# Optimization experiments

Measured on AMD Instinct MI355X. Metric: run time of the kernel, lower is better.

Reference implementation:

```python
import math
import jax, jax.numpy as jnp
from jax import lax
import numpy as np

D_MODEL = 1024
BATCH = 4
SEQ = 4096
DEPTH = 2

BRANCH_WIDTH = D_MODEL // 2
N_BRANCHES = 3
EPS = 1e-6

A_HEADS = 4
A_DK = BRANCH_WIDTH // A_HEADS
A_DV = BRANCH_WIDTH // A_HEADS
A_CHUNK = 64

B_HEADS = 4
B_DK = BRANCH_WIDTH // B_HEADS
B_DV = BRANCH_WIDTH // B_HEADS
B_CONV = 4
B_CONV_CH = B_HEADS * (2 * B_DK + B_DV)
B_CHUNK = 64

C_Q_HEADS = 8
C_KV_HEADS = 2
C_GROUP = C_Q_HEADS // C_KV_HEADS
C_HEAD_DIM = BRANCH_WIDTH // C_Q_HEADS
WINDOW = 128
C_BLOCK = 128
N_BUCKETS = 32
MAX_DISTANCE = 128

IN_WIDTHS = (
    A_HEADS * A_DK, A_HEADS * A_DK, A_HEADS * A_DV, A_HEADS * A_DV,
    B_CONV_CH, B_HEADS * B_DV, B_HEADS, B_HEADS,
    C_Q_HEADS * C_HEAD_DIM, C_KV_HEADS * C_HEAD_DIM,
    C_KV_HEADS * C_HEAD_DIM, C_Q_HEADS * C_HEAD_DIM,
    N_BRANCHES * D_MODEL,
)
N_IN = sum(IN_WIDTHS)


F32 = jnp.float32


def _rmsnorm(x, w):
    x32 = x.astype(F32)
    y = x32 * lax.rsqrt(jnp.mean(x32 * x32, axis=-1, keepdims=True) + EPS)
    return (y * w.astype(F32)).astype(x.dtype)


def _gated_rmsnorm(o, gate, w):
    y = o * lax.rsqrt(jnp.mean(o * o, axis=-1, keepdims=True) + EPS) * w.astype(F32)
    return y * jax.nn.silu(gate)


def _l2norm(t):
    return t * lax.rsqrt(jnp.sum(t * t, axis=-1, keepdims=True) + EPS)


def _causal_conv(x, w):
    return lax.conv_general_dilated(
        x, w[:, None, :].astype(x.dtype), window_strides=(1,), padding=[(B_CONV - 1, 0)],
        dimension_numbers=('NWC', 'WIO', 'NWC'), feature_group_count=x.shape[-1])


def _t5_bucket(dist):
    max_exact = N_BUCKETS // 2
    d_f = jnp.maximum(dist, 1).astype(F32)
    large = max_exact + (jnp.log(d_f / max_exact) / math.log(MAX_DISTANCE / max_exact)
                         * (N_BUCKETS - max_exact)).astype(jnp.int32)
    large = jnp.minimum(large, N_BUCKETS - 1)
    return jnp.where(dist < max_exact, dist, large)


def _band_dist():
    i = jnp.arange(C_BLOCK)[:, None]
    j = jnp.arange(2 * C_BLOCK)[None, :]
    return i + C_BLOCK - j


def _band_bias(rel_bias):
    bucket = _t5_bucket(jnp.maximum(_band_dist(), 0))
    bias = rel_bias.astype(F32)[bucket]
    return bias.transpose(2, 0, 1).reshape(C_KV_HEADS, C_GROUP, C_BLOCK, 2 * C_BLOCK)


def _hgrn2_branch(q, f, i, g, lb, norm_w):
    Bn, S, _ = q.shape
    n = S // A_CHUNK
    q = jax.nn.silu(q.astype(F32))
    z = f.astype(F32)
    log_f = jnp.logaddexp(jnp.log(lb), jnp.log1p(-lb) + jax.nn.log_sigmoid(z))
    k = (1.0 - lb) * jax.nn.sigmoid(-z)

    def chunks(t, d):
        return t.reshape(Bn, n, A_CHUNK, A_HEADS, d).transpose(1, 0, 3, 2, 4)

    qc, kc, gc = chunks(q, A_DK), chunks(k, A_DK), chunks(log_f, A_DK)
    vc = chunks(i.astype(F32), A_DV)
    causal = jnp.tril(jnp.ones((A_CHUNK, A_CHUNK), dtype=bool))[:, :, None]

    def step(state, inp):
        qb, kb, vb, gb = inp
        b = jnp.cumsum(gb, axis=2)
        diff = b[:, :, :, None, :] - b[:, :, None, :, :]
        decay = jnp.exp(jnp.where(causal, diff, -jnp.inf))
        scores = jnp.einsum('bhtk,bhsk,bhtsk->bhts', qb, kb, decay)
        o = (jnp.einsum('bhts,bhsv->bhtv', scores, vb)
             + jnp.einsum('bhtk,bhkv->bhtv', qb * jnp.exp(b), state))
        b_end = b[:, :, -1:, :]
        state = (state * jnp.exp(b_end[:, :, 0, :, None])
                 + jnp.einsum('bhsk,bhsv->bhkv', kb * jnp.exp(b_end - b), vb))
        return state, o

    state0 = jnp.zeros((Bn, A_HEADS, A_DK, A_DV), F32)
    _, o = lax.scan(step, state0, (qc, kc, vc, gc))
    o = o.transpose(1, 0, 3, 2, 4).reshape(Bn, S, A_HEADS, A_DV)
    gate = g.astype(F32).reshape(Bn, S, A_HEADS, A_DV)
    return _gated_rmsnorm(o, gate, norm_w).reshape(Bn, S, A_HEADS * A_DV)


def _gated_deltanet_branch(qkv, z, beta_logit, a_logit, conv_w, a_log, dt_bias, norm_w):
    Bn, S, _ = qkv.shape
    n = S // B_CHUNK
    C = B_CHUNK
    qkv = jax.nn.silu(_causal_conv(qkv, conv_w)).astype(F32)
    q, k, v = jnp.split(qkv, [B_HEADS * B_DK, 2 * B_HEADS * B_DK], axis=-1)
    q = _l2norm(q.reshape(Bn, S, B_HEADS, B_DK)) * (B_DK ** -0.5)
    k = _l2norm(k.reshape(Bn, S, B_HEADS, B_DK))
    v = v.reshape(Bn, S, B_HEADS, B_DV)
    beta = jax.nn.sigmoid(beta_logit.astype(F32))
    g = -jnp.exp(a_log.astype(F32)) * jax.nn.softplus(a_logit.astype(F32) + dt_bias.astype(F32))

    def chunks4(t):
        return t.reshape(Bn, n, C, B_HEADS, t.shape[-1]).transpose(1, 0, 3, 2, 4)

    def chunks3(t):
        return t.reshape(Bn, n, C, B_HEADS).transpose(1, 0, 3, 2)

    qc, kc, vc = chunks4(q), chunks4(k), chunks4(v)
    bc, gcum = chunks3(beta), jnp.cumsum(chunks3(g), axis=-1)
    incl = jnp.tril(jnp.ones((C, C), dtype=bool))
    strict = jnp.tril(jnp.ones((C, C), dtype=bool), k=-1)
    L = jnp.exp(jnp.where(incl, gcum[..., :, None] - gcum[..., None, :], -jnp.inf))
    kb = kc * bc[..., None]
    A = jnp.where(strict, jnp.einsum('nbhtd,nbhsd->nbhts', kb, kc) * L, 0.0)
    eye = jnp.eye(C, dtype=F32)
    T = lax.linalg.triangular_solve(eye + A, jnp.broadcast_to(eye, A.shape),
                                    left_side=True, lower=True, unit_diagonal=True)
    u = T @ (vc * bc[..., None])
    w = T @ (kb * jnp.exp(gcum)[..., None])
    qk = jnp.where(incl, jnp.einsum('nbhtd,nbhsd->nbhts', qc, kc) * L, 0.0)
    q_dec = qc * jnp.exp(gcum)[..., None]
    k_dec = kc * jnp.exp(gcum[..., -1:] - gcum)[..., None]
    g_end = jnp.exp(gcum[..., -1])

    def step(state, inp):
        qk_c, u_c, w_c, qd_c, kd_c, ge_c = inp
        v_new = u_c - jnp.einsum('bhtk,bhkv->bhtv', w_c, state)
        o = (jnp.einsum('bhtk,bhkv->bhtv', qd_c, state)
             + jnp.einsum('bhts,bhsv->bhtv', qk_c, v_new))
        state = state * ge_c[..., None, None] + jnp.einsum('bhsk,bhsv->bhkv', kd_c, v_new)
        return state, o

    state0 = jnp.zeros((Bn, B_HEADS, B_DK, B_DV), F32)
    _, o = lax.scan(step, state0, (qk, u, w, q_dec, k_dec, g_end))
    o = o.transpose(1, 0, 3, 2, 4).reshape(Bn, S, B_HEADS, B_DV)
    gate = z.astype(F32).reshape(Bn, S, B_HEADS, B_DV)
    return _gated_rmsnorm(o, gate, norm_w).reshape(Bn, S, B_HEADS * B_DV)


def _swa_sink_branch(q, k, v, g, sinks, bias_blk):
    Bn, S, _ = q.shape
    nb = S // C_BLOCK
    qb = q.astype(F32).reshape(Bn, nb, C_BLOCK, C_KV_HEADS, C_GROUP, C_HEAD_DIM)

    def band(t):
        t = t.astype(F32).reshape(Bn, S, C_KV_HEADS, C_HEAD_DIM)
        t = jnp.pad(t, ((0, 0), (C_BLOCK, 0), (0, 0), (0, 0)))
        t = t.reshape(Bn, nb + 1, C_BLOCK, C_KV_HEADS, C_HEAD_DIM)
        return jnp.concatenate([t[:, :-1], t[:, 1:]], axis=2)

    kb, vb = band(k), band(v)
    logits = jnp.einsum('bnqhgd,bnkhd->bnhgqk', qb, kb) * (C_HEAD_DIM ** -0.5) + bias_blk
    dist = _band_dist()
    key_pos = jnp.arange(nb)[:, None] * C_BLOCK + jnp.arange(2 * C_BLOCK)[None, :] - C_BLOCK
    mask = ((dist >= 0) & (dist < WINDOW))[None, :, :] & (key_pos >= 0)[:, None, :]
    logits = jnp.where(mask[None, :, None, None], logits, -jnp.inf)
    sink = jnp.broadcast_to(sinks.astype(F32).reshape(C_KV_HEADS, C_GROUP)[:, :, None, None],
                            logits.shape[:-1] + (1,))
    probs = jax.nn.softmax(jnp.concatenate([logits, sink], axis=-1), axis=-1)[..., :-1]
    o = jnp.einsum('bnhgqk,bnkhd->bnqhgd', probs, vb).reshape(Bn, S, C_Q_HEADS * C_HEAD_DIM)
    return o * jax.nn.silu(g.astype(F32))


def setup_inputs(seed: int = 0) -> dict:
    key = jax.random.key(seed)
    ks = jax.random.split(key, 15)
    nrm = jax.random.normal
    x = nrm(ks[0], (BATCH, SEQ, D_MODEL), F32)
    norm_w = 1.0 + 0.02 * nrm(ks[1], (DEPTH, D_MODEL), F32)
    w_in = nrm(ks[2], (DEPTH, D_MODEL, N_IN), F32) * (D_MODEL ** -0.5)
    conv_w = nrm(ks[3], (DEPTH, B_CONV, B_CONV_CH), F32) * (B_CONV ** -0.5)
    a_log = jnp.log(jax.random.uniform(ks[4], (DEPTH, B_HEADS), F32, 1.0, 16.0))
    dt = jnp.exp(jax.random.uniform(ks[5], (DEPTH, B_HEADS), F32, math.log(1e-3), math.log(0.1)))
    dt_bias = dt + jnp.log(-jnp.expm1(-dt))
    lb_param = 0.1 * nrm(ks[6], (DEPTH, A_HEADS * A_DK), F32)
    norm_a = 1.0 + 0.02 * nrm(ks[7], (DEPTH, A_DV), F32)
    norm_b = 1.0 + 0.02 * nrm(ks[8], (DEPTH, B_DV), F32)
    sinks = 0.5 * nrm(ks[9], (DEPTH, C_Q_HEADS), F32)
    rel_bias = 0.5 * nrm(ks[10], (N_BUCKETS, C_Q_HEADS), F32)
    w_branch = nrm(ks[11], (DEPTH, N_BRANCHES, BRANCH_WIDTH, D_MODEL), F32) * (BRANCH_WIDTH ** -0.5)
    w_out = nrm(ks[12], (DEPTH, D_MODEL, D_MODEL), F32) * (D_MODEL ** -0.5)
    final_norm = 1.0 + 0.02 * nrm(ks[13], (D_MODEL,), F32)
    return {'x': x, 'norm_w': norm_w, 'w_in': w_in, 'conv_w': conv_w, 'a_log': a_log,
            'dt_bias': dt_bias, 'lb_param': lb_param, 'norm_a': norm_a, 'norm_b': norm_b,
            'sinks': sinks, 'rel_bias': rel_bias, 'w_branch': w_branch, 'w_out': w_out,
            'final_norm': final_norm}


def reference(x, norm_w, w_in, conv_w, a_log, dt_bias, lb_param, norm_a, norm_b,
              sinks, rel_bias, w_branch, w_out, final_norm):
    Bn, S, _ = x.shape
    split_points = np.cumsum(IN_WIDTHS)[:-1].tolist()
    lb_all = jnp.cumsum(jax.nn.softmax(lb_param.astype(F32), axis=0), axis=0)
    lb_all = lb_all - lb_all[0:1]
    bias_blk = _band_bias(rel_bias)
    for l in range(DEPTH):
        h = _rmsnorm(x, norm_w[l])
        proj = h @ w_in[l]
        (a_q, a_f, a_i, a_g, b_qkv, b_z, b_beta, b_a,
         c_q, c_k, c_v, c_g, gate_logits) = jnp.split(proj, split_points, axis=-1)
        y_a = _hgrn2_branch(a_q, a_f, a_i, a_g, lb_all[l], norm_a[l])
        y_b = _gated_deltanet_branch(b_qkv, b_z, b_beta, b_a, conv_w[l], a_log[l],
                                     dt_bias[l], norm_b[l])
        y_c = _swa_sink_branch(c_q, c_k, c_v, c_g, sinks[l], bias_blk)
        ys = jnp.stack([y_a, y_b, y_c], axis=2).astype(x.dtype)
        lifted = jnp.einsum('bsnc,ncd->bsnd', ys, w_branch[l])
        gates = jax.nn.sigmoid(gate_logits.reshape(Bn, S, N_BRANCHES, D_MODEL))
        merged = jnp.sum(gates * lifted, axis=2)
        x = x + merged @ w_out[l]
    return _rmsnorm(x, final_norm)
```

## Files before the change

kernel.hip:

```cpp
#include <hip/hip_runtime.h>
#include <hip/hip_cooperative_groups.h>
#include <cstdio>
#include <cstdint>
namespace cg = cooperative_groups;

typedef unsigned short bf16_t;
typedef short bf16x8 __attribute__((ext_vector_type(8)));
typedef float f32x4 __attribute__((ext_vector_type(4)));
typedef float f32x2 __attribute__((ext_vector_type(2)));
typedef unsigned u32x4 __attribute__((ext_vector_type(4)));
typedef unsigned u32x2 __attribute__((ext_vector_type(2)));
typedef __bf16 bf16x2v __attribute__((ext_vector_type(2)));

constexpr int BATCH = 4, SEQ = 4096, M = BATCH * SEQ, D = 1024, DEPTH = 2;
constexpr int NORIG = 8456;
constexpr int NMIX = 5376;
constexpr int NGATE = 3072;
constexpr int NALL = NMIX + NGATE;
constexpr int LDP = NMIX;
constexpr int PC_AQ = 0, PC_AI = 1024, PC_AG = 1536, PC_BQKV = 2048, PC_BZ = 3584, PC_CQ = 4096, PC_CK = 4608, PC_CV = 4736, PC_CG = 4864;
constexpr float EPS = 1e-6f;
constexpr int NTHREADS = 512;
constexpr int LDS_BYTES = 155648;
#define DIAG_ZERO_C 0
// ... 302 lines not shown
#pragma unroll
                for (int e = 0; e < 8; ++e) { float v = 0.f; if (l == 1) { const int k = col0 + bj * 128 - 512 + e; v = 1.0f / (1.0f + __expf(lb_param[k] - lb_param[512 + k])); } lb[bj][e] = v; }
#pragma unroll
            for (int ai = 0; ai < 2; ++ai)
#pragma unroll
                for (int m = 0; m < 4; ++m) { float* rowp = AF + (size_t)(row0 + ai * 128 + m * 16) * 512 + (col0 - 512);
#pragma unroll
                    for (int bj = 0; bj < 2; ++bj) { const f32x4 v0 = acc[ai][bj][m][0], v1 = acc[ai][bj][m][1]; f32x4 o0, o1;
#pragma unroll
                        for (int e = 0; e < 4; ++e) { o0[e] = lb[bj][e] + (1.0f - lb[bj][e]) * sigmoidf_(v0[e]); o1[e] = lb[bj][4 + e] + (1.0f - lb[bj][4 + e]) * sigmoidf_(v1[e]); }
                        *(f32x4*)(rowp + bj * 128) = o0; *(f32x4*)(rowp + bj * 128 + 4) = o1; } }
        } else {
            const int act = pn < 2 ? 1 : ((pn == 16 || pn == 17) ? 2 : 0);
#pragma unroll
            for (int ai = 0; ai < 2; ++ai)
#pragma unroll
                for (int m = 0; m < 4; ++m) { bf16_t* rowp = P + (size_t)(row0 + ai * 128 + m * 16) * LDP + col0;
#pragma unroll
                    for (int bj = 0; bj < 2; ++bj) { f32x4 v0 = acc[ai][bj][m][0], v1 = acc[ai][bj][m][1];
                        if (act == 1) {
#pragma unroll
                            for (int e = 0; e < 4; ++e) { v0[e] = siluf_(v0[e]); v1[e] = siluf_(v1[e]); } }
                        else if (act == 2) { v0 = v0 * 0.125f; v1 = v1 * 0.125f; }
                        u32x4 w; w.x = pk2(v0[0], v0[1]); w.y = pk2(v0[2], v0[3]); w.z = pk2(v1[0], v1[1]); w.w = pk2(v1[2], v1[3]);
                        *(u32x4*)(rowp + bj * 128) = w;
                        if (pn >= 8 && pn < 14) { const int row = row0 + ai * 128 + m * 16, tc = row & 63;
                            if (tc >= 61) *(u32x4*)((bf16_t*)(ws + WS_HALO) + ((size_t)(row >> 6) * 3 + (tc - 61)) * 1536 + (col0 + bj * 128 - PC_BQKV)) = w; } } }
        }
        return false;
    }
};
struct EpiGates {
    static constexpr bool PERM = true;
    unsigned char* ws;
    __device__ __forceinline__ bool operator()(acc_t& acc, const pg8::Unit& u, int wr, int wc, int fr, int fq) const {
        const int row0 = u.pm * 256 + wr * 64 + fr, br = u.pn >> 2, d0 = (u.pn & 3) * 256 + wc * 32 + 8 * fq;
#pragma unroll
        for (int ai = 0; ai < 2; ++ai)
#pragma unroll
            for (int m = 0; m < 4; ++m) { bf16_t* rowp = gate_ptr(ws, br, (size_t)(row0 + ai * 128 + m * 16), d0);
#pragma unroll
                for (int bj = 0; bj < 2; ++bj) { const f32x4 v0 = acc[ai][bj][m][0], v1 = acc[ai][bj][m][1];
                    u32x4 w; w.x = pk2(sigmoidf_(v0[0]), sigmoidf_(v0[1])); w.y = pk2(sigmoidf_(v0[2]), sigmoidf_(v0[3])); w.z = pk2(sigmoidf_(v1[0]), sigmoidf_(v1[1])); w.w = pk2(sigmoidf_(v1[2]), sigmoidf_(v1[3]));
                    *(u32x4*)(rowp + bj * 128) = w; } }
        return false;
    }
};
struct EpiLift {
    static constexpr bool PERM = true;
    unsigned char* ws;
    __device__ __forceinline__ bool operator()(acc_t& acc, const pg8::Unit& u, int wr, int wc, int fr, int fq) const {
        bf16_t* MG = (bf16_t*)(ws + WS_HB);
        const int row0 = u.pm * 256 + wr * 64 + fr, d0 = u.pn * 256 + wc * 32 + 8 * fq, s = u.kb;
        u32x4 ga[2][2], gb[2][2];
        auto gload = [&](int g, int slot) { const size_t row = (size_t)(row0 + (g >> 2) * 128 + (g & 3) * 16);
#pragma unroll
            for (int bj = 0; bj < 2; ++bj) { ga[slot][bj] = *(const u32x4*)gate_ptr(ws, s, row, d0 + bj * 128); if (s < 2) gb[slot][bj] = *(const u32x4*)gate_ptr(ws, s + 1, row, d0 + bj * 128); } };
        gload(0, 0);
#pragma unroll
        for (int g = 0; g < 8; ++g) { const int ai = g >> 2, m = g & 3, slot = g & 1; const size_t row = (size_t)(row0 + ai * 128 + m * 16);
            if (g + 1 < 8) gload(g + 1, slot ^ 1);
#pragma unroll
            for (int bj = 0; bj < 2; ++bj) { const u32x4 a4 = ga[slot][bj];
                f32x4 fa = (f32x4){bf_lo(a4.x), bf_hi(a4.x), bf_lo(a4.y), bf_hi(a4.y)}, fb = (f32x4){bf_lo(a4.z), bf_hi(a4.z), bf_lo(a4.w), bf_hi(a4.w)};
                if (s < 2) { const u32x4 b4 = gb[slot][bj];
                    fa[0] *= __builtin_amdgcn_rcpf(fmaxf(bf_lo(b4.x), 1e-30f)); fa[1] *= __builtin_amdgcn_rcpf(fmaxf(bf_hi(b4.x), 1e-30f));
                    fa[2] *= __builtin_amdgcn_rcpf(fmaxf(bf_lo(b4.y), 1e-30f)); fa[3] *= __builtin_amdgcn_rcpf(fmaxf(bf_hi(b4.y), 1e-30f));
                    fb[0] *= __builtin_amdgcn_rcpf(fmaxf(bf_lo(b4.z), 1e-30f)); fb[1] *= __builtin_amdgcn_rcpf(fmaxf(bf_hi(b4.z), 1e-30f));
                    fb[2] *= __builtin_amdgcn_rcpf(fmaxf(bf_lo(b4.w), 1e-30f)); fb[3] *= __builtin_amdgcn_rcpf(fmaxf(bf_hi(b4.w), 1e-30f)); }
                const f32x4 v0 = acc[ai][bj][m][0] * fa, v1 = acc[ai][bj][m][1] * fb;
                acc[ai][bj][m][0] = v0; acc[ai][bj][m][1] = v1;
                if (s == 2) { u32x4 w; w.x = pk2(v0[0], v0[1]); w.y = pk2(v0[2], v0[3]); w.z = pk2(v1[0], v1[1]); w.w = pk2(v1[2], v1[3]);
                    *(u32x4*)(MG + row * D + d0 + bj * 128) = w; }
            }
        }
        return s < 2;
    }
};
struct EpiOut {
    static constexpr bool PERM = false;
    const float* xin; float* out;
    __device__ __forceinline__ bool operator()(acc_t& acc, const pg8::Unit& u, int wr, int wc, int fr, int fq) const {
        const int row0 = u.pm * 256 + wr * 64 + fr, col0 = u.pn * 256 + wc * 32 + 4 * fq;
#pragma unroll
        for (int ai = 0; ai < 2; ++ai)
#pragma unroll
            for (int m = 0; m < 4; ++m) { const size_t off = (size_t)(row0 + ai * 128 + m * 16) * D + col0;
#pragma unroll
                for (int bj = 0; bj < 2; ++bj)
#pragma unroll
                    for (int n = 0; n < 2; ++n) { const f32x4 xv = *(const f32x4*)(xin + off + bj * 128 + n * 16); *(f32x4*)(out + off + bj * 128 + n * 16) = xv + acc[ai][bj][m][n]; }
                asm volatile("" ::: "memory"); }
        return false;
    }
};
struct SegLift { static __device__ __forceinline__ int a(int s) { return PC_AG + (s >= 1 ? PC_BZ - PC_AG : 0) + (s >= 2 ? PC_CG - PC_BZ : 0); } static __device__ __forceinline__ int b(int s) { return s * 512; } };
__device__ __forceinline__ void phase_inproj(const Params& p, int l, unsigned char* lds) {
    pg8::Gemm g{(const bf16_t*)(p.ws + WS_HB), (const bf16_t*)(p.ws + WS_WIN), D, D, D};
    pg8::StaticOrder S; S.init(M, NMIX, (int)gridDim.x, bid_(), 1);
    EpiInproj E{p.ws, p.lb_param, l};
    pg8::gemm_phase<EpiInproj, pg8::StaticOrder, pg8::SegNone, true, true>((PG8_LAS unsigned char*)lds, g, S, E);
}
__device__ __forceinline__ void phase_gates(const Params& p, unsigned char* lds) {
    pg8::Gemm g{(const bf16_t*)(p.ws + WS_HB), (const bf16_t*)(p.ws + WS_WIN) + (size_t)NMIX * D, D, D, D};
    pg8::StaticOrder S; S.init(M, NGATE, (int)gridDim.x, bid_(), 1);
    EpiGates E{p.ws};
    pg8::gemm_phase<EpiGates, pg8::StaticOrder, pg8::SegNone, true, true>((PG8_LAS unsigned char*)lds, g, S, E);
}
__device__ __forceinline__ void phase_lift(const Params& p, unsigned char* lds) {
    pg8::Gemm g{(const bf16_t*)(p.ws + WS_P), (const bf16_t*)(p.ws + WS_WB), LDP, 1536, 512};
    pg8::StaticOrder S; S.init(M, D, (int)gridDim.x, bid_(), 3);
    EpiLift E{p.ws};
    pg8::gemm_phase<EpiLift, pg8::StaticOrder, SegLift, false, true>((PG8_LAS unsigned char*)lds, g, S, E);
}
__device__ __forceinline__ void phase_outproj(const Params& p, const float* xin, unsigned char* lds) {
    pg8::Gemm g{(const bf16_t*)(p.ws + WS_HB), (const bf16_t*)(p.ws + WS_WO), D, D, D};
    pg8::StaticOrder S; S.init(M, D, (int)gridDim.x, bid_(), 1);
    EpiOut E{xin, p.out};
    pg8::gemm_phase<EpiOut, pg8::StaticOrder, pg8::SegNone, false, true>((PG8_LAS unsigned char*)lds, g, S, E);
}

constexpr int A_TB = 16;
__device__ __forceinline__ void mixer_a(const Params& p, int bh, int vs, unsigned char* lds, int dry) {
    const int tid = tid_(), lane = tid & 63, wave = tid >> 6, r = lane >> 4, i = lane & 15;
    const int b = bh >> 2, h = bh & 3;
    bf16_t* P = (bf16_t*)(p.ws + WS_P); const float* AF = (const float*)(p.ws + WS_AF);
    constexpr int BUF = 8192 + 8192 + 2048;
    float* obuf = (float*)(lds + 2 * BUF);
    const size_t row0 = (size_t)b * SEQ;
    const int fr_row = tid >> 5, fr_c4 = (tid & 31) * 4;
    const int q_row = tid >> 5, q_c4 = (tid & 31) * 4;
    const int i_row = (tid >> 3) & 15, i_c4 = (tid & 7) * 4;
    f32x4 pf; u32x2 pq; u32x2 pi;
    auto gload = [&](int t0) {
        pf = *(const f32x4*)(AF + (row0 + t0 + fr_row) * 512 + h * 128 + fr_c4);
        pq = *(const u32x2*)(P + (row0 + t0 + q_row) * LDP + PC_AQ + h * 128 + q_c4);
        if (tid < 128) pi = *(const u32x2*)(P + (row0 + t0 + i_row) * LDP + PC_AI + h * 128 + vs * 32 + i_c4);
    };
    auto lstore = [&](int bufi) {
        float* fb = (float*)(lds + bufi * BUF); float* qb = fb + 2048; float* ib = qb + 2048;
        *(f32x4*)(fb + fr_row * 128 + fr_c4) = pf;
        *(f32x4*)(qb + q_row * 128 + q_c4) = (f32x4){bf_lo(pq.x), bf_hi(pq.x), bf_lo(pq.y), bf_hi(pq.y)};
        if (tid < 128) *(f32x4*)(ib + i_row * 32 + i_c4) = (f32x4){bf_lo(pi.x), bf_hi(pi.x), bf_lo(pi.y), bf_hi(pi.y)};
    };
    float S[8];
#pragma unroll
    for (int j = 0; j < 8; ++j) S[j] = 0.f;
    gload(0); lstore(0); __syncthreads();
    constexpr int NB = SEQ / A_TB;
    for (int bt = 0; bt < NB; ++bt) {
        const int cur = bt & 1;
        if (bt + 1 < NB) gload((bt + 1) * A_TB);
        const float* fb = (const float*)(lds + cur * BUF); const float* qb = fb + 2048; const float* ib = qb + 2048;
#pragma unroll 4
        for (int t = 0; t < A_TB; ++t) {
            const f32x4 f0 = *(const f32x4*)(fb + t * 128 + 8 * i), f1 = *(const f32x4*)(fb + t * 128 + 8 * i + 4);
            const f32x4 q0 = *(const f32x4*)(qb + t * 128 + 8 * i), q1 = *(const f32x4*)(qb + t * 128 + 8 * i + 4);
            const float iv = ib[t * 32 + wave * 4 + r];
            float pa = 0.f, pb = 0.f;
            S[0] = iv + f0[0] * (S[0] - iv); pa += q0[0] * S[0];
            S[1] = iv + f0[1] * (S[1] - iv); pb += q0[1] * S[1];
            S[2] = iv + f0[2] * (S[2] - iv); pa += q0[2] * S[2];
            S[3] = iv + f0[3] * (S[3] - iv); pb += q0[3] * S[3];
            S[4] = iv + f1[0] * (S[4] - iv); pa += q1[0] * S[4];
            S[5] = iv + f1[1] * (S[5] - iv); pb += q1[1] * S[5];
            S[6] = iv + f1[2] * (S[6] - iv); pa += q1[2] * S[6];
            S[7] = iv + f1[3] * (S[7] - iv); pb += q1[3] * S[7];
            const float o = row16_sum(pa + pb);
            if (i == 0) obuf[t * 32 + wave * 4 + r] = o;
        }
        __syncthreads();
        if (!dry) { const int t = tid >> 5, v = tid & 31; P[(row0 + bt * A_TB + t) * LDP + PC_AI + h * 128 + vs * 32 + v] = (bf16_t)f2bf(obuf[t * 32 + v]); }
        if (bt + 1 < NB) lstore(cur ^ 1);
        __syncthreads();
    }
// ... 256 lines not shown
                const int t = mt * 16 + fr, d = (nt - 8) * 16 + 4 * fq;
                if (!dry) *(u32x2*)(P + (row0 + t) * LDP + 512 + h * 128 + d) = pack4(acc); }
            else { const f32x4 acc = mma_tile<2>(XT + nt * 16 * 72, 72, TM + mt * 16 * 72, 72, (f32x4){0.f, 0.f, 0.f, 0.f}, fr, fq);
                const int v = nt * 16 + fr, t = mt * 16 + 4 * fq;
                if (!dry) *(u32x2*)(P + (row0 + (v >> 1)) * LDP + PC_BQKV + 1024 + h * 128 + (v & 1) * 64 + t) = pack4(acc); } } }
#pragma unroll
    for (int i2 = 0; i2 < 2; ++i2) { const int ck = tid + 512 * i2, k = ck >> 3, c8 = (ck & 7) * 8;
        const u32x4 v = *(const u32x4*)(KT2 + k * 72 + c8);
        if (!dry) *(u32x4*)(P + (row0 + (k >> 1)) * LDP + PC_BQKV + 512 + h * 128 + (k & 1) * 64 + c8) = v; }
}

constexpr int BS_NV = 32;
__device__ __forceinline__ void bscan_block(const Params& p, int blk, unsigned char* lds, int dry) {
    const int tid = tid_(), lane = tid & 63, wave = tid >> 6, fr = lane & 15, fq = lane >> 4;
    const int bh = blk >> 2, v0 = (blk & 3) * BS_NV, b = bh >> 2, h = bh & 3;
    const int wv = wave & 1, wt = wave >> 1;
    bf16_t* P = (bf16_t*)(p.ws + WS_P); const float* GC = (const float*)(p.ws + WS_GC); const bf16_t* QKG = (const bf16_t*)(p.ws + WS_QK);
    bf16_t* ST = (bf16_t*)lds;
    bf16_t* Wt = (bf16_t*)(lds + 8704);
    bf16_t* QD = (bf16_t*)(lds + 26112);
    bf16_t* KDT = (bf16_t*)(lds + 43520);
    bf16_t* QK = (bf16_t*)(lds + 61952);
    bf16_t* VNT = (bf16_t*)(lds + 71168);
    bf16_t* UT = (bf16_t*)(lds + 75776);
    const size_t row0 = (size_t)b * SEQ;
    f32x4 Sacc[2];
    Sacc[0] = (f32x4){0.f, 0.f, 0.f, 0.f}; Sacc[1] = (f32x4){0.f, 0.f, 0.f, 0.f};
    LDS_BARRIER();
    for (int e = tid; e < BS_NV * 136 / 2; e += NTHREADS) ((unsigned*)ST)[e] = 0u;
    for (int e = tid; e < 64 * 72 / 2; e += NTHREADS) ((unsigned*)QK)[e] = 0u;
    u32x4 rw[2], ru, rq[2], rk[2], rqk; float rge = 0.f;
    const int qk_tile = tid >> 5, qk_tm = qk_tile < 1 ? 0 : (qk_tile < 3 ? 1 : (qk_tile < 6 ? 2 : 3)), qk_tn = qk_tile - qk_tm * (qk_tm + 1) / 2;
    bf16_t* qk_dst = QK + (qk_tm * 16 + ((tid >> 1) & 15)) * 72 + qk_tn * 16 + (tid & 1) * 8;
    auto load_g1 = [&](int c) {
#pragma unroll
        for (int i2 = 0; i2 < 2; ++i2) { const int ck = tid + 512 * i2; rw[i2] = *(const u32x4*)(P + (row0 + c * 64 + (ck >> 4)) * LDP + 512 + h * 128 + (ck & 15) * 8); }
        if (tid < 256) { const int v = v0 + (tid >> 3); ru = *(const u32x4*)(P + (row0 + c * 64 + (v >> 1)) * LDP + PC_BQKV + 1024 + h * 128 + (v & 1) * 64 + (tid & 7) * 8); } };
    auto load_g2 = [&](int c) {
#pragma unroll
        for (int i2 = 0; i2 < 2; ++i2) { const int ck = tid + 512 * i2;
            rq[i2] = *(const u32x4*)(P + (row0 + c * 64 + (ck >> 4)) * LDP + PC_BQKV + h * 128 + (ck & 15) * 8);
            const int k = ck >> 3; rk[i2] = *(const u32x4*)(P + (row0 + c * 64 + (k >> 1)) * LDP + PC_BQKV + 512 + h * 128 + (k & 1) * 64 + (ck & 7) * 8); }
        if (tid < 320) rqk = *(const u32x4*)(QKG + (size_t)((b * 64 + c) * 4 + h) * 2560 + tid * 8);
        rge = GC[(row0 + c * 64 + 63) * 4 + h]; };
    auto store_g1 = [&]() {
#pragma unroll
        for (int i2 = 0; i2 < 2; ++i2) { const int ck = tid + 512 * i2; *(u32x4*)(Wt + (ck >> 4) * 136 + (ck & 15) * 8) = rw[i2]; }
        if (tid < 256) *(u32x4*)(UT + (tid >> 3) * 72 + (tid & 7) * 8) = ru; };
    float ge = 1.f;
    auto store_g2 = [&]() {
#pragma unroll
        for (int i2 = 0; i2 < 2; ++i2) { const int ck = tid + 512 * i2;
            *(u32x4*)(QD + (ck >> 4) * 136 + (ck & 15) * 8) = rq[i2]; *(u32x4*)(KDT + (ck >> 3) * 72 + (ck & 7) * 8) = rk[i2]; }
        if (tid < 320) *(u32x4*)qk_dst = rqk;
        ge = __expf(rge); };
#define LDFRAG(base, row, pitch, ks) (*(const bf16x8*)((base) + (row) * (pitch) + (ks) * 32 + fq * 8))
#define MFMA16(bfrag, afrag, acc) __builtin_amdgcn_mfma_f32_16x16x32_bf16(bfrag, afrag, acc, 0, 0, 0)
    load_g1(0); load_g2(0);
    LDS_BARRIER();
    store_g1(); load_g1(1);
    const int vrow = 16 * wv + fr;
#pragma unroll 1
    for (int c = 0; c < 64; ++c) {
        LDS_BARRIER();
        store_g2(); if (c + 1 < 64) load_g2(c + 1);
        bf16x8 sfr[4];
#pragma unroll
        for (int ks = 0; ks < 4; ++ks) sfr[ks] = LDFRAG(ST, vrow, 136, ks);
        { f32x4 acc = (f32x4){0.f, 0.f, 0.f, 0.f};
#pragma unroll
          for (int ks = 0; ks < 4; ++ks) acc = MFMA16(LDFRAG(Wt, wt * 16 + fr, 136, ks), sfr[ks], acc);
          const f32x4 u4 = unpack4(*(const u32x2*)(UT + vrow * 72 + wt * 16 + 4 * fq));
          *(u32x2*)(VNT + vrow * 72 + wt * 16 + 4 * fq) = pack4(u4 - acc); }
        LDS_BARRIER();
        if (c + 1 < 64) { store_g1(); if (c + 2 < 64) load_g1(c + 2); }
        bf16x8 vfr[2];
#pragma unroll
        for (int ks = 0; ks < 2; ++ks) vfr[ks] = LDFRAG(VNT, vrow, 72, ks);
        { f32x4 acc = (f32x4){0.f, 0.f, 0.f, 0.f};
#pragma unroll
          for (int ks = 0; ks < 4; ++ks) acc = MFMA16(sfr[ks], LDFRAG(QD, wt * 16 + fr, 136, ks), acc);
#pragma unroll
          for (int ks = 0; ks < 2; ++ks) acc = MFMA16(vfr[ks], LDFRAG(QK, wt * 16 + fr, 72, ks), acc);
          if (!dry) *(u32x2*)(P + (row0 + c * 64 + wt * 16 + fr) * LDP + PC_BQKV + 1024 + h * 128 + v0 + 16 * wv + 4 * fq) = pack4(acc); }
#pragma unroll
        for (int i2 = 0; i2 < 2; ++i2) { const int kt = 2 * wt + i2; f32x4 acc = Sacc[i2] * ge;
#pragma unroll
            for (int ks = 0; ks < 2; ++ks) acc = MFMA16(LDFRAG(KDT, kt * 16 + fr, 72, ks), vfr[ks], acc);
            Sacc[i2] = acc;
            *(u32x2*)(ST + vrow * 136 + kt * 16 + 4 * fq) = pack4(acc); }
    }
#undef LDFRAG
#undef MFMA16
}

__device__ __forceinline__ unsigned char* a_state_row(unsigned char* ws, size_t row0, int h, int v) {
    return ws + WS_AF + (row0 + (size_t)(v >> 1)) * 2048 + (size_t)h * 512 + (size_t)(v & 1) * 256;
}
__device__ __forceinline__ void ax1_unit(const Params& p, int unit, unsigned char* lds, int dry) {
    const int tid = tid_(), lane = tid & 63, wave = tid >> 6, fr = lane & 15, fq = lane >> 4;
    const int h = unit & 3, c = (unit >> 2) & 63, b = unit >> 8;
    bf16_t* P = (bf16_t*)(p.ws + WS_P); const float* AF = (const float*)(p.ws + WS_AF); float* DEC = (float*)(p.ws + WS_DEC);
    constexpr int BP = 132;
    float* BF = (float*)lds;
    bf16_t* QM = (bf16_t*)(lds + 33792);
    bf16_t* KM = (bf16_t*)(lds + 51200);
    bf16_t* KET = (bf16_t*)(lds + 68608);
    bf16_t* VT = (bf16_t*)(lds + 87040);
    bf16_t* SC = (bf16_t*)(lds + 105472);
    const size_t row0 = (size_t)b * SEQ + (size_t)c * 64;
    const int rA = tid >> 3, cA = (tid & 7) * 16;
    const int tB = tid & 63, cB = (tid >> 6) * 16;
    LDS_BARRIER();
    f32x4 fA[4];
#pragma unroll
    for (int i = 0; i < 4; ++i) { fA[i] = *(const f32x4*)(AF + (row0 + rA) * 512 + h * 128 + cA + 4 * i);
        *(f32x4*)(BF + rA * BP + cA + 4 * i) = (f32x4){__logf(fA[i][0]), __logf(fA[i][1]), __logf(fA[i][2]), __logf(fA[i][3])}; }
    f32x4 fB[4]; u32x4 vB[2];
#pragma unroll
    for (int i = 0; i < 4; ++i) fB[i] = *(const f32x4*)(AF + (row0 + tB) * 512 + h * 128 + cB + 4 * i);
#pragma unroll
    for (int i = 0; i < 2; ++i) vB[i] = *(const u32x4*)(P + (row0 + tB) * LDP + PC_AI + h * 128 + cB + 8 * i);
    u32x4 qA[2];
#pragma unroll
    for (int i = 0; i < 2; ++i) qA[i] = *(const u32x4*)(P + (row0 + rA) * LDP + PC_AQ + h * 128 + cA + 8 * i);
    LDS_BARRIER();
    if (tid < 128) { float s = 0.f;
#pragma unroll
        for (int t = 0; t < 64; ++t) { s += BF[t * BP + tid]; BF[t * BP + tid] = s; } }
    LDS_BARRIER();
    {
      float qv[16] = {bf_lo(qA[0].x), bf_hi(qA[0].x), bf_lo(qA[0].y), bf_hi(qA[0].y), bf_lo(qA[0].z), bf_hi(qA[0].z), bf_lo(qA[0].w), bf_hi(qA[0].w),
                      bf_lo(qA[1].x), bf_hi(qA[1].x), bf_lo(qA[1].y), bf_hi(qA[1].y), bf_lo(qA[1].z), bf_hi(qA[1].z), bf_lo(qA[1].w), bf_hi(qA[1].w)};
      unsigned wm[8], wk[8], wh[8];
#pragma unroll
      for (int i = 0; i < 4; ++i) { const f32x4 bt = *(const f32x4*)(BF + rA * BP + cA + 4 * i), bm = *(const f32x4*)(BF + 31 * BP + cA + 4 * i);
          float qm[4], km[4], qh[4];
#pragma unroll
          for (int e = 0; e < 4; ++e) { const float q = qv[4 * i + e], kk = 1.0f - fA[i][e]; qm[e] = q * __expf(bt[e] - bm[e]); km[e] = kk * __expf(bm[e] - bt[e]); qh[e] = q * __expf(bt[e]); }
          wm[2 * i] = pk2(qm[0], qm[1]); wm[2 * i + 1] = pk2(qm[2], qm[3]); wk[2 * i] = pk2(km[0], km[1]); wk[2 * i + 1] = pk2(km[2], km[3]); wh[2 * i] = pk2(qh[0], qh[1]); wh[2 * i + 1] = pk2(qh[2], qh[3]); }
      *(u32x4*)(QM + rA * 136 + cA) = (u32x4){wm[0], wm[1], wm[2], wm[3]}; *(u32x4*)(QM + rA * 136 + cA + 8) = (u32x4){wm[4], wm[5], wm[6], wm[7]};
      *(u32x4*)(KM + rA * 136 + cA) = (u32x4){wk[0], wk[1], wk[2], wk[3]}; *(u32x4*)(KM + rA * 136 + cA + 8) = (u32x4){wk[4], wk[5], wk[6], wk[7]};
      bf16_t* qg = P + (row0 + rA) * LDP + PC_AQ + h * 128 + cA;
      if (!dry) { *(u32x4*)qg = (u32x4){wh[0], wh[1], wh[2], wh[3]}; *(u32x4*)(qg + 8) = (u32x4){wh[4], wh[5], wh[6], wh[7]}; } }
    {
#pragma unroll
      for (int i = 0; i < 4; ++i) { const f32x4 bt = *(const f32x4*)(BF + tB * BP + cB + 4 * i), be = *(const f32x4*)(BF + 63 * BP + cB + 4 * i);
          const unsigned w0 = pk2((1.0f - fB[i][0]) * __expf(be[0] - bt[0]), (1.0f - fB[i][1]) * __expf(be[1] - bt[1])), w1 = pk2((1.0f - fB[i][2]) * __expf(be[2] - bt[2]), (1.0f - fB[i][3]) * __expf(be[3] - bt[3]));
          bf16_t* kt = KET + (cB + 4 * i) * 72 + tB;
          kt[0] = (bf16_t)(w0 & 0xffffu); kt[72] = (bf16_t)(w0 >> 16); kt[144] = (bf16_t)(w1 & 0xffffu); kt[216] = (bf16_t)(w1 >> 16); }
#pragma unroll
      for (int i = 0; i < 2; ++i) { bf16_t* vt = VT + (cB + 8 * i) * 72 + tB;
          vt[0 * 72] = (bf16_t)(vB[i].x & 0xffffu); vt[1 * 72] = (bf16_t)(vB[i].x >> 16); vt[2 * 72] = (bf16_t)(vB[i].y & 0xffffu); vt[3 * 72] = (bf16_t)(vB[i].y >> 16);
          vt[4 * 72] = (bf16_t)(vB[i].z & 0xffffu); vt[5 * 72] = (bf16_t)(vB[i].z >> 16); vt[6 * 72] = (bf16_t)(vB[i].w & 0xffffu); vt[7 * 72] = (bf16_t)(vB[i].w >> 16); } }
    if (tid < 128 && !dry) DEC[(size_t)unit * 128 + tid] = __expf(BF[63 * BP + tid]);
    LDS_BARRIER();
#pragma unroll
    for (int i2 = 0; i2 < 2; ++i2) { const int ti = 2 * wave + i2, tm = ti >> 2, tn = ti & 3; const int t = tm * 16 + fr, s0 = tn * 16 + 4 * fq; f32x4 o = (f32x4){0.f, 0.f, 0.f, 0.f};
        if (tn <= tm) { const f32x4 acc = mma_tile<4>(QM + tm * 16 * 136, 136, KM + tn * 16 * 136, 136, (f32x4){0.f, 0.f, 0.f, 0.f}, fr, fq);
#pragma unroll
            for (int e = 0; e < 4; ++e) o[e] = (s0 + e <= t) ? acc[e] : 0.f; }
        *(u32x2*)(SC + t * 72 + s0) = pack4(o); }
    LDS_BARRIER();
    { const int vrow = 16 * wave + fr;
      bf16x8 vfr[2];
#pragma unroll
      for (int ks = 0; ks < 2; ++ks) vfr[ks] = *(const bf16x8*)(VT + vrow * 72 + ks * 32 + fq * 8);
// ... 220 lines not shown
                a = dot2u(kk.w, qp[4 * c + 3], a); }
            const int dist = i + 128 - j; const bool ok = (dist >= 0) && (dist < 128) && !(first && j < 128);
            s[u] = ok ? a + sBias[g * 128 + (dist & 127)] : -1e30f;
        }
        float gm = fmaxf(fmaxf(fmaxf(s[0], s[1]), fmaxf(s[2], s[3])), fmaxf(fmaxf(s[4], s[5]), fmaxf(s[6], s[7])));
        const float mnew = fmaxf(mrun, gm); const float corr = __expf(mrun - mnew); mrun = mnew;
        float ps = 0.f; unsigned pp[4];
        float pe[8];
#pragma unroll
        for (int u = 0; u < 8; ++u) { pe[u] = __expf(s[u] - mnew); }
#pragma unroll
        for (int u = 0; u < 4; ++u) { pp[u] = pk2(pe[2 * u], pe[2 * u + 1]); ps += bf_lo(pp[u]) + bf_hi(pp[u]); }
        lrun = lrun * corr + ps;
#pragma unroll
        for (int d = 0; d < 64; ++d) {
            const u32x4 vt = *(const u32x4*)(sVT + d * VTP + j0);
            float a = o[d] * corr;
            a = dot2u(vt.x, pp[0], a);
            a = dot2u(vt.y, pp[1], a);
            a = dot2u(vt.z, pp[2], a);
            a = dot2u(vt.w, pp[3], a);
            o[d] = a;
        }
    }
    float inv = 1.0f / lrun;
#if DIAG_ZERO_C
    inv = 0.f;
#endif
    bf16_t* gp = P + rowq * LDP + PC_CG + hq * 64;
#pragma unroll
    for (int c = 0; c < 8; ++c) {
        const u32x4 gv = *(const u32x4*)(gp + c * 8); u32x4 ov;
        ov.x = pk2(o[8 * c + 0] * inv * siluf_(bf_lo(gv.x)), o[8 * c + 1] * inv * siluf_(bf_hi(gv.x)));
        ov.y = pk2(o[8 * c + 2] * inv * siluf_(bf_lo(gv.y)), o[8 * c + 3] * inv * siluf_(bf_hi(gv.y)));
        ov.z = pk2(o[8 * c + 4] * inv * siluf_(bf_lo(gv.z)), o[8 * c + 5] * inv * siluf_(bf_hi(gv.z)));
        ov.w = pk2(o[8 * c + 6] * inv * siluf_(bf_lo(gv.w)), o[8 * c + 7] * inv * siluf_(bf_hi(gv.w)));
        if (!dry) *(u32x4*)(gp + c * 8) = ov;
    }
}


#if DIAG_NAIVE_C
__device__ __forceinline__ void mixer_c_naive(const Params& p, int l, int unit) {
    const int tid = tid_();
    const int kvh = unit & 1, nb = (unit >> 1) & 31, b = unit >> 6;
    bf16_t* P = (bf16_t*)(p.ws + WS_P);
    const int g = tid >> 7, i = tid & 127, hq = kvh * 4 + g;
    const size_t rowq = (size_t)b * SEQ + (size_t)nb * 128 + i;
    float q[64], o[64];
#pragma unroll
    for (int d = 0; d < 64; ++d) { q[d] = bf2f(P[rowq * LDP + PC_CQ + hq * 64 + d]); o[d] = 0.f; }
    float m = p.sinks[l * 8 + hq], lsum = 1.0f;
    const int tpos = nb * 128 + i;
    for (int kp = tpos - 127; kp <= tpos; ++kp) {
        if (kp < 0) continue;
        const size_t rowk = (size_t)b * SEQ + kp;
        float s = 0.f;
#pragma unroll
        for (int d = 0; d < 64; ++d) s += q[d] * bf2f(P[rowk * LDP + PC_CK + kvh * 64 + d]);
        s += p.rel_bias[(int)kBucket[tpos - kp] * 8 + hq];
        const float mn = fmaxf(m, s); const float corr = __expf(m - mn); const float pe = __expf(s - mn); m = mn;
        lsum = lsum * corr + pe;
#pragma unroll
        for (int d = 0; d < 64; ++d) o[d] = o[d] * corr + pe * bf2f(P[rowk * LDP + PC_CV + kvh * 64 + d]);
    }
    const float inv = 1.0f / lsum;
#pragma unroll
    for (int d = 0; d < 64; ++d) { const size_t a = rowq * LDP + PC_CG + hq * 64 + d; P[a] = (bf16_t)f2bf(o[d] * inv * siluf_(bf2f(P[a]))); }
}
#endif
__device__ __forceinline__ void phase_mixers(const Params& p, int l, unsigned char* lds, int dry, int mask) {
    const int vb = bid_(), G = gridDim.x;
#pragma unroll 1
    for (int u = vb; u < 1024; u += G) { if (mask & 2) bpre_unit(p, l, u, lds, dry); if (mask & 1) ax1_unit(p, u, lds, dry); }
    if (mask & 4) {
#pragma unroll 1
    for (int u = vb; u < 256; u += G) cmma_unit(p, l, u, lds, dry); }
}
__device__ __forceinline__ void phase_scan(const Params& p, int l, unsigned char* lds, int dry, int mask) {
    const int vb = bid_();
    if (vb < 64) { if (mask & 2) bscan_block(p, vb, lds, dry); }
    else if (vb < 192) { if ((mask & 1) && !dry) a2_block(p, vb - 64, lds); }
}
__device__ __forceinline__ void phase_finalize(const Params& p, int l) {
    const int tid = tid_(), lane = tid & 63, wave = tid >> 6;
    bf16_t* P = (bf16_t*)(p.ws + WS_P);
    const int hh = lane >> 4, v8 = (lane & 15) * 8;
    float wa[8], wb[8];
#pragma unroll
    for (int e = 0; e < 8; ++e) { wa[e] = p.norm_a[l * 128 + v8 + e]; wb[e] = p.norm_b[l * 128 + v8 + e]; }
    const int gw = bid_() * 8 + wave, NGW = gridDim.x * 8;
    for (int m = gw; m < M; m += NGW) {
        bf16_t* pr = P + (size_t)m * LDP;
#pragma unroll
        for (int br = 0; br < 2; ++br) {
            const int ocol = br == 0 ? PC_AI + hh * 128 + v8 : PC_BQKV + 1024 + hh * 128 + v8;
            const int gcol = br == 0 ? PC_AG + hh * 128 + v8 : PC_BZ + hh * 128 + v8;
            const u32x4 ov = *(const u32x4*)(pr + ocol); const u32x4 gv = *(const u32x4*)(pr + gcol);
            float o[8] = {bf_lo(ov.x), bf_hi(ov.x), bf_lo(ov.y), bf_hi(ov.y), bf_lo(ov.z), bf_hi(ov.z), bf_lo(ov.w), bf_hi(ov.w)};
            float gt[8] = {bf_lo(gv.x), bf_hi(gv.x), bf_lo(gv.y), bf_hi(gv.y), bf_lo(gv.z), bf_hi(gv.z), bf_lo(gv.w), bf_hi(gv.w)};
            float ss = 0.f;
#pragma unroll
            for (int e = 0; e < 8; ++e) ss += o[e] * o[e];
            ss = row16_sum(ss);
            const float rs = 1.0f / sqrtf(ss * (1.0f / 128.0f) + EPS);
            float y[8];
#pragma unroll
            for (int e = 0; e < 8; ++e) y[e] = o[e] * rs * (br == 0 ? wa[e] : wb[e]) * siluf_(gt[e]);
            u32x4 yo; yo.x = pk2(y[0], y[1]); yo.y = pk2(y[2], y[3]); yo.z = pk2(y[4], y[5]); yo.w = pk2(y[6], y[7]);
            *(u32x4*)(pr + gcol) = yo;
        }
    }
}

__device__ __forceinline__ int launder_i(int v) { asm volatile("" : "+s"(v)); return v; }
__device__ __forceinline__ Params launder(Params p) {
    asm volatile("" : "+s"(p.x), "+s"(p.norm_w), "+s"(p.w_in), "+s"(p.conv_w), "+s"(p.a_log), "+s"(p.dt_bias), "+s"(p.lb_param), "+s"(p.norm_a));
    asm volatile("" : "+s"(p.norm_b), "+s"(p.sinks), "+s"(p.rel_bias), "+s"(p.w_branch), "+s"(p.w_out), "+s"(p.final_norm), "+s"(p.out), "+s"(p.ws));
    return p;
}
#define XB_TMO      128
#define XB_XCNT(j)  (256  + 64 * (j))
#define XB_XSUB(j)  (1280 + 64 * (j))
#define XB_XGEN(j)  (2304 + 64 * (j))
#define XB_TOP      3328
#define XB_TOPGEN   3392
#define XCD_BAR_WORDS 3456
#define XB_SPIN_CAP (1u << 18)

__device__ __forceinline__ unsigned xb_ld(unsigned* p)              { return __hip_atomic_load(p, __ATOMIC_RELAXED, __HIP_MEMORY_SCOPE_AGENT); }
__device__ __forceinline__ unsigned xb_add(unsigned* p, unsigned v) { return __hip_atomic_fetch_add(p, v, __ATOMIC_RELAXED, __HIP_MEMORY_SCOPE_AGENT); }
__device__ __forceinline__ unsigned xb_xcc_id() { return (unsigned)__builtin_amdgcn_s_getreg((3 << 11) | 20) & 0xFu; }
#define XB_SPIN(cond, bar) do { unsigned _sp = 0; while (cond) { __builtin_amdgcn_s_sleep(1); \
    if ((++_sp & 255u) == 0u) { if (xb_ld(&(bar)[XB_TMO])) break; if (_sp > XB_SPIN_CAP) { atomicAdd(&(bar)[XB_TMO], 1u); break; } } } } while (0)

struct XcdBarrier {
    unsigned* bar; unsigned x;
    volatile __attribute__((address_space(3))) unsigned* st;
};

__device__ __forceinline__ XcdBarrier xcd_barrier_post(unsigned* bar, volatile __attribute__((address_space(3))) unsigned* st) {
    XcdBarrier b; b.bar = bar; b.x = xb_xcc_id(); b.st = st;
    if (threadIdx.x == 0) (void)xb_add(&bar[XB_XCNT(b.x)], 1u);
    return b;
}
__device__ __forceinline__ void xcd_barrier_complete(unsigned* bar, unsigned x, unsigned& nloc, unsigned& nx) {
    const unsigned G = gridDim.x * gridDim.y * gridDim.z;
    unsigned sum, cnt, mine, sp = 0u;
    for (;;) {
        sum = 0u; cnt = 0u; mine = 0u;
#pragma unroll
        for (unsigned j = 0; j < 16; ++j) { const unsigned c = xb_ld(&bar[XB_XCNT(j)]); sum += c; cnt += (c > 0u) ? 1u : 0u; mine = (j == x) ? c : mine; }
        if (sum == G) break;
        __builtin_amdgcn_s_sleep(1);
        if ((++sp & 255u) == 0u) { if (xb_ld(&bar[XB_TMO])) break; if (sp > XB_SPIN_CAP) { atomicAdd(&bar[XB_TMO], 1u); break; } }
    }
    nloc = mine > 0u ? mine : 1u; nx = cnt > 0u ? cnt : 1u;
}

__device__ __forceinline__ void xcd_barrier(const XcdBarrier& b) {
    asm volatile("s_waitcnt vmcnt(0)" ::: "memory");
    __syncthreads();
    if (threadIdx.x == 0) {
        unsigned* bar = b.bar;
        __builtin_amdgcn_s_waitcnt(0);
        unsigned nloc = b.st[0], nx = b.st[1];
        if (nloc == 0u) { xcd_barrier_complete(bar, b.x, nloc, nx); b.st[0] = nloc; b.st[1] = nx; }
        const unsigned old = xb_add(&bar[XB_XSUB(b.x)], 1u);
        const unsigned gen = old / nloc;
        if (old + 1u == (gen + 1u) * nloc) {
            __builtin_amdgcn_fence(__ATOMIC_RELEASE, "agent");
            asm volatile("s_waitcnt vmcnt(0)" ::: "memory");
            const unsigned og = xb_add(&bar[XB_TOP], 1u);
            const unsigned tg = og / nx;
            if (og + 1u == (tg + 1u) * nx) xb_add(&bar[XB_TOPGEN], 1u);
            else XB_SPIN(xb_ld(&bar[XB_TOPGEN]) == tg, bar);
            __builtin_amdgcn_fence(__ATOMIC_ACQUIRE, "agent");
            xb_add(&bar[XB_XGEN(b.x)], 1u);
            asm volatile("s_waitcnt vmcnt(0)" ::: "memory");
        } else {
            XB_SPIN(xb_ld(&bar[XB_XGEN(b.x)]) == gen, bar);
            __builtin_amdgcn_fence(__ATOMIC_ACQUIRE, "agent");
            asm volatile("s_waitcnt vmcnt(0)" ::: "memory");
        }
    }
    __syncthreads();
}


__global__ void __launch_bounds__(NTHREADS, 2) fwd_megakernel(Params p) {
    extern __shared__ __attribute__((aligned(16))) unsigned char lds[];
    cg::grid_group grid = cg::this_grid();
    volatile __attribute__((address_space(3))) unsigned* bst = (volatile __attribute__((address_space(3))) unsigned*)((__attribute__((address_space(3))) unsigned char*)lds + (LDS_BYTES - 16));
    if (threadIdx.x < 4) bst[threadIdx.x] = 0u;
    __syncthreads();
    XcdBarrier xbar = xcd_barrier_post((unsigned*)(p.ws + WS_BAR), bst);
#define GRID_BAR() xcd_barrier(xbar)
#pragma unroll 1
    for (int l0 = 0; l0 < DEPTH; ++l0) {
        { const Params q = launder(p); const int l = launder_i(l0); phase_convert_weights(q, l, lds); }
        __syncthreads();
        { const Params q = launder(p); const int l = launder_i(l0); phase_rowpass<0>(q, (l == 0) ? q.x : q.out, q.norm_w + (size_t)l * D, l, lds); }
        grid.sync();
#if DIAG_DUP == 1
        { const Params q = launder(p); const int l = launder_i(l0); phase_convert_weights(q, l, lds); }
        __syncthreads();
        { const Params q = launder(p); const int l = launder_i(l0); phase_rowpass<0>(q, (l == 0) ? q.x : q.out, q.norm_w + (size_t)l * D, l, lds); }
        GRID_BAR();
#endif
#if DIAG_DUP == 7
        { const Params q = launder(p); const int l = launder_i(l0); phase_convert_weights(q, l, lds); }
        GRID_BAR();
#endif
#if DIAG_DUP == 8
        { const Params q = launder(p); const int l = launder_i(l0); phase_rowpass<0>(q, (l == 0) ? q.x : q.out, q.norm_w + (size_t)l * D, l, lds); }
        GRID_BAR();
#endif
#if DIAG_DUP == 2
        { const Params q = launder(p); const int l = launder_i(l0); phase_inproj(q, l, lds); }
        GRID_BAR();
#endif
        { const Params q = launder(p); const int l = launder_i(l0); phase_inproj(q, l, lds); }
        GRID_BAR();
#if DIAG_DUP >= 10 && DIAG_DUP < 20
        { const Params q = launder(p); const int l = launder_i(l0); phase_mixers(q, l, lds, launder_i(DIAG_DRYMODE), launder_i(DIAG_DUP - 10)); }
        GRID_BAR();
#endif
        { const Params q = launder(p); const int l = launder_i(l0); phase_mixers(q, l, lds, launder_i(0), launder_i(7)); }
        GRID_BAR();
#if DIAG_DUP >= 20 && DIAG_DUP < 30
        { const Params q = launder(p); const int l = launder_i(l0); phase_scan(q, l, lds, launder_i(1), launder_i(DIAG_DUP - 20)); }
        GRID_BAR();
#endif
        { const Params q = launder(p); const int l = launder_i(l0); phase_scan(q, l, lds, launder_i(0), launder_i(3)); }
        GRID_BAR();
        { const Params q = launder(p); const int l = launder_i(l0); phase_finalize(q, l); }
#if DIAG_DUP == 4
        { const Params q = launder(p); phase_gates(q, lds); }
        GRID_BAR();
#endif
        { const Params q = launder(p); phase_gates(q, lds); }
        GRID_BAR();
#if DIAG_DUP == 5
        { const Params q = launder(p); phase_lift(q, lds); }
        GRID_BAR();
#endif
        { const Params q = launder(p); phase_lift(q, lds); }
        GRID_BAR();
        { const Params q = launder(p); const int l = launder_i(l0); phase_outproj(q, (l == 0) ? q.x : q.out, lds); }
        GRID_BAR();
#if DIAG_DUP == 6
        GRID_BAR(); GRID_BAR(); GRID_BAR(); GRID_BAR(); GRID_BAR(); GRID_BAR(); GRID_BAR(); GRID_BAR(); GRID_BAR(); GRID_BAR();
#endif
    }
    { const Params q = launder(p); phase_rowpass<1>(q, q.out, q.final_norm, 0, lds); }
}

extern "C" void kernel_launch(void* const* d_in, const int* in_sizes, int n_in, void* d_out, int out_size, void* d_ws, size_t ws_size, hipStream_t stream) {
    static int grid_blocks = 0;
    if (grid_blocks == 0) {
        if (n_in != 14 || in_sizes[0] != M * D || out_size != M * D || ws_size < WS_END) {
            fprintf(stderr, "kernel_launch: unexpected shapes n_in=%d in0=%d out=%d ws=%zu (need %zu)\n", n_in, n_in > 0 ? in_sizes[0] : -1, out_size, ws_size, (size_t)WS_END); grid_blocks = -1; return; }
        int dev = 0, cus = 0, per_cu = 0;
        hipGetDevice(&dev);
        hipDeviceGetAttribute(&cus, hipDeviceAttributeMultiprocessorCount, dev);
        hipFuncSetAttribute((const void*)fwd_megakernel, hipFuncAttributeMaxDynamicSharedMemorySize, LDS_BYTES);
        hipOccupancyMaxActiveBlocksPerMultiprocessor(&per_cu, (const void*)fwd_megakernel, NTHREADS, LDS_BYTES);
        if (per_cu < 1) { fprintf(stderr, "kernel_launch: occupancy query says %d blocks/CU\n", per_cu); per_cu = 1; }
        if (per_cu > 1) per_cu = 1;
        grid_blocks = cus * per_cu;
        if (grid_blocks < 256) { fprintf(stderr, "kernel_launch: needs >= 256 resident blocks, got %d\n", grid_blocks); grid_blocks = -1; return; }
    }
    if (grid_blocks < 0) return;
    Params p{};
    p.x = (const float*)d_in[0]; p.norm_w = (const float*)d_in[1]; p.w_in = (const float*)d_in[2]; p.conv_w = (const float*)d_in[3];
    p.a_log = (const float*)d_in[4]; p.dt_bias = (const float*)d_in[5]; p.lb_param = (const float*)d_in[6]; p.norm_a = (const float*)d_in[7];
    p.norm_b = (const float*)d_in[8]; p.sinks = (const float*)d_in[9]; p.rel_bias = (const float*)d_in[10]; p.w_branch = (const float*)d_in[11];
    p.w_out = (const float*)d_in[12]; p.final_norm = (const float*)d_in[13];
    p.out = (float*)d_out; p.ws = (unsigned char*)d_ws;
    (void)hipMemsetAsync((char*)d_ws + WS_BAR, 0, 16384, stream);
    void* args[] = {&p};
    hipError_t e = hipLaunchCooperativeKernel((const void*)fwd_megakernel, dim3(grid_blocks), dim3(NTHREADS), args, LDS_BYTES, stream);
    if (e != hipSuccess) fprintf(stderr, "cooperative launch failed: %s (grid %d)\n", hipGetErrorString(e), grid_blocks);
}
```

Measured before the change: 1.561 ms.

## Double-buffer residual loads in outproj epilogue and remap DeltaNet output rows

The out-projection epilogue now loads the residual for the next row group into registers while it adds and stores the current group, so global load latency can overlap the stores. The gated DeltaNet chunk output is written with a permuted row/column mapping so each wave's stores cover fewer, more contiguous row segments, and the finalize pass reads it back through the matching inverse mapping. The second layer's post-rowpass grid.sync is replaced with the custom XCD barrier. Diagnostic DIAG_DUP hooks and a dry flag for finalize are also added. The permuted layout has to match exactly between writer and reader, and the prefetch raises register use.

```diff
diff --git a/kernel.hip b/kernel.hip
--- a/kernel.hip
+++ b/kernel.hip
@@ -408,15 +408,16 @@
     const float* xin; float* out;
     __device__ __forceinline__ bool operator()(acc_t& acc, const pg8::Unit& u, int wr, int wc, int fr, int fq) const {
         const int row0 = u.pm * 256 + wr * 64 + fr, col0 = u.pn * 256 + wc * 32 + 4 * fq;
-#pragma unroll
-        for (int ai = 0; ai < 2; ++ai)
-#pragma unroll
-            for (int m = 0; m < 4; ++m) { const size_t off = (size_t)(row0 + ai * 128 + m * 16) * D + col0;
-#pragma unroll
-                for (int bj = 0; bj < 2; ++bj)
-#pragma unroll
-                    for (int n = 0; n < 2; ++n) { const f32x4 xv = *(const f32x4*)(xin + off + bj * 128 + n * 16); *(f32x4*)(out + off + bj * 128 + n * 16) = xv + acc[ai][bj][m][n]; }
-                asm volatile("" ::: "memory"); }
+        f32x4 xv[2][4];
+        auto gload = [&](int g, int slot) { const size_t off = (size_t)(row0 + (g >> 2) * 128 + (g & 3) * 16) * D + col0;
+#pragma unroll
+            for (int q = 0; q < 4; ++q) xv[slot][q] = *(const f32x4*)(xin + off + (q >> 1) * 128 + (q & 1) * 16); };
+        gload(0, 0);
+#pragma unroll
+        for (int g = 0; g < 8; ++g) { const int ai = g >> 2, m = g & 3, slot = g & 1; const size_t off = (size_t)(row0 + ai * 128 + m * 16) * D + col0;
+            if (g + 1 < 8) gload(g + 1, slot ^ 1);
+#pragma unroll
+            for (int q = 0; q < 4; ++q) *(f32x4*)(out + off + (q >> 1) * 128 + (q & 1) * 16) = xv[slot][q] + acc[ai][q >> 1][m][q & 1]; }
         return false;
     }
 };
@@ -839,7 +840,8 @@
           for (int ks = 0; ks < 4; ++ks) acc = MFMA16(sfr[ks], LDFRAG(QD, wt * 16 + fr, 136, ks), acc);
 #pragma unroll
           for (int ks = 0; ks < 2; ++ks) acc = MFMA16(vfr[ks], LDFRAG(QK, wt * 16 + fr, 72, ks), acc);
-          if (!dry) *(u32x2*)(P + (row0 + c * 64 + wt * 16 + fr) * LDP + PC_BQKV + 1024 + h * 128 + v0 + 16 * wv + 4 * fq) = pack4(acc); }
+          { const int t = wt * 16 + fr;
+            if (!dry) *(u32x2*)(P + (row0 + c * 64 + (v0 >> 1) + (t >> 2)) * LDP + PC_BQKV + 1024 + h * 128 + (t & 3) * 32 + 16 * wv + 4 * fq) = pack4(acc); } }
 #pragma unroll
         for (int i2 = 0; i2 < 2; ++i2) { const int kt = 2 * wt + i2; f32x4 acc = Sacc[i2] * ge;
 #pragma unroll
@@ -1226,7 +1228,7 @@
     if (vb < 64) { if (mask & 2) bscan_block(p, vb, lds, dry); }
     else if (vb < 192) { if ((mask & 1) && !dry) a2_block(p, vb - 64, lds); }
 }
-__device__ __forceinline__ void phase_finalize(const Params& p, int l) {
+__device__ __forceinline__ void phase_finalize(const Params& p, int l, int dry) {
     const int tid = tid_(), lane = tid & 63, wave = tid >> 6;
     bf16_t* P = (bf16_t*)(p.ws + WS_P);
     const int hh = lane >> 4, v8 = (lane & 15) * 8;
@@ -1238,9 +1240,10 @@
         bf16_t* pr = P + (size_t)m * LDP;
 #pragma unroll
         for (int br = 0; br < 2; ++br) {
-            const int ocol = br == 0 ? PC_AI + hh * 128 + v8 : PC_BQKV + 1024 + hh * 128 + v8;
+            const int ocol = br == 0 ? PC_AI + hh * 128 + v8 : PC_BQKV + 1024 + hh * 128 + (m & 3) * 32 + (v8 & 31);
             const int gcol = br == 0 ? PC_AG + hh * 128 + v8 : PC_BZ + hh * 128 + v8;
-            const u32x4 ov = *(const u32x4*)(pr + ocol); const u32x4 gv = *(const u32x4*)(pr + gcol);
+            const bf16_t* po = br == 0 ? pr : P + (size_t)((m & ~63) + 16 * (v8 >> 5) + ((m & 63) >> 2)) * LDP;
+            const u32x4 ov = *(const u32x4*)(po + ocol); const u32x4 gv = *(const u32x4*)(pr + gcol);
             float o[8] = {bf_lo(ov.x), bf_hi(ov.x), bf_lo(ov.y), bf_hi(ov.y), bf_lo(ov.z), bf_hi(ov.z), bf_lo(ov.w), bf_hi(ov.w)};
             float gt[8] = {bf_lo(gv.x), bf_hi(gv.x), bf_lo(gv.y), bf_hi(gv.y), bf_lo(gv.z), bf_hi(gv.z), bf_lo(gv.w), bf_hi(gv.w)};
             float ss = 0.f;
@@ -1252,7 +1255,7 @@
 #pragma unroll
             for (int e = 0; e < 8; ++e) y[e] = o[e] * rs * (br == 0 ? wa[e] : wb[e]) * siluf_(gt[e]);
             u32x4 yo; yo.x = pk2(y[0], y[1]); yo.y = pk2(y[2], y[3]); yo.z = pk2(y[4], y[5]); yo.w = pk2(y[6], y[7]);
-            *(u32x4*)(pr + gcol) = yo;
+            if (!dry) *(u32x4*)(pr + gcol) = yo;
         }
     }
 }
@@ -1345,7 +1348,7 @@
         { const Params q = launder(p); const int l = launder_i(l0); phase_convert_weights(q, l, lds); }
         __syncthreads();
         { const Params q = launder(p); const int l = launder_i(l0); phase_rowpass<0>(q, (l == 0) ? q.x : q.out, q.norm_w + (size_t)l * D, l, lds); }
-        grid.sync();
+        if (l0 == 0) grid.sync(); else GRID_BAR();
 #if DIAG_DUP == 1
         { const Params q = launder(p); const int l = launder_i(l0); phase_convert_weights(q, l, lds); }
         __syncthreads();
@@ -1378,7 +1381,11 @@
 #endif
         { const Params q = launder(p); const int l = launder_i(l0); phase_scan(q, l, lds, launder_i(0), launder_i(3)); }
         GRID_BAR();
-        { const Params q = launder(p); const int l = launder_i(l0); phase_finalize(q, l); }
+#if DIAG_DUP == 9
+        { const Params q = launder(p); const int l = launder_i(l0); phase_finalize(q, l, launder_i(1)); }
+        GRID_BAR();
+#endif
+        { const Params q = launder(p); const int l = launder_i(l0); phase_finalize(q, l, launder_i(0)); }
 #if DIAG_DUP == 4
         { const Params q = launder(p); phase_gates(q, lds); }
         GRID_BAR();
@@ -1391,6 +1398,9 @@
 #endif
         { const Params q = launder(p); phase_lift(q, lds); }
         GRID_BAR();
+#if DIAG_DUP == 30
+        if (l0 == 0) { { const Params q = launder(p); phase_outproj(q, q.x, lds); } GRID_BAR(); }
+#endif
         { const Params q = launder(p); const int l = launder_i(l0); phase_outproj(q, (l == 0) ? q.x : q.out, lds); }
         GRID_BAR();
 #if DIAG_DUP == 6
```

After: 1.520 ms. 1.03x faster.
